# Kernel tuning notes

Measured on AMD Instinct MI355X. Metric: run time of the kernel, lower is better.

Reference implementation:

```python
"""Hybrid post-norm (DeepNorm) decoder layer with two parallel causal token mixers and a
product-key expert-retrieval channel mixer.

Inputs:
  x : (BATCH, SEQ, D_MODEL) float32 residual stream
  p : (DEPTH, BATCH, SEQ, 256) float32 per-layer input embeddings
  plus all learned parameters (see setup_inputs).
Output: (BATCH, SEQ, D_MODEL).

Per layer l:
  proj = h @ W_in[l]  -> [q | f | i | g | v_pool | gate_a | gate_b]
  y_a  = HGRN2(q, f, i, g) @ W_a          (gated linear recurrence, state expansion, chunkwise)
  y_b  = MultiScalePool(v_pool)           (causal trailing means over 2/4/8/16, minus token, per-group map, scale)
  h    = LN1(alpha*h + (sig(gate_a)*y_a + sig(gate_b)*y_b) @ W_out)
  h    = LN2(alpha*h + PEER(h) + sig(h @ W_pg) * (p[l] @ W_pp))
"""
import jax, jax.numpy as jnp
from jax import lax
import numpy as np

D_MODEL = 1024
BATCH = 8
SEQ = 4096
DEPTH = 1

HG_HEADS = 8
HG_DK = 128
HG_DV = 128
HG_WIDTH = HG_HEADS * HG_DK
HG_CHUNK = 32
POOL_WINDOWS = (2, 4, 8, 16)
POOL_GROUPS = 4
POOL_GROUP = 128
POOL_WIDTH = POOL_GROUPS * POOL_GROUP
POOL_OUT_GROUP = D_MODEL // POOL_GROUPS
MAX_WIN = 16
IN_WIDTHS = (HG_WIDTH, HG_WIDTH, HG_WIDTH, HG_WIDTH, POOL_WIDTH, D_MODEL, D_MODEL)
IN_COLS = sum(IN_WIDTHS)
IN_SPLITS = tuple(int(s) for s in np.cumsum(IN_WIDTHS)[:-1])
PEER_HEADS = 8
PEER_NKEYS = 128
PEER_EXPERTS = PEER_NKEYS * PEER_NKEYS
PEER_QDIM = 256
PEER_HALF = PEER_QDIM // 2
PEER_TOPK = 16
PEER_TOKEN_BLOCK = 128
PLE_DIM = 256
ALPHA = (2.0 * DEPTH) ** 0.25
BETA = (8.0 * DEPTH) ** -0.25
LN_EPS = 1e-5
RMS_EPS = 1e-6


def layer_norm(x, g, b):
    xf = x.astype(jnp.float32)
    mu = jnp.mean(xf, axis=-1, keepdims=True)
    var = jnp.mean(jnp.square(xf - mu), axis=-1, keepdims=True)
    return ((xf - mu) * lax.rsqrt(var + LN_EPS) * g + b).astype(x.dtype)


def hgrn2_mixer(q, f_logit, i, g, lb, norm_g):
    """q, f_logit, i, g: (B, S, HG_WIDTH); lb: (HG_WIDTH,); norm_g: (HG_DV,).
    S_t = diag(f_t) S_{t-1} + (1 - f_t) i_t^T ; o_t = S_t^T q_t, chunkwise."""
    B, S, _ = q.shape
    f32 = jnp.float32
    nc = S // HG_CHUNK
    f = lb + (1.0 - lb) * jax.nn.sigmoid(f_logit.astype(f32))
    k = 1.0 - f
    logf = jnp.log(f)

    def heads(t, d):
        return t.reshape(B, nc, HG_CHUNK, HG_HEADS, d).transpose(0, 3, 1, 2, 4)

    qh = heads(jax.nn.silu(q.astype(f32)) * (HG_DK ** -0.5), HG_DK)
    kh = heads(k, HG_DK)
    vh = heads(i.astype(f32), HG_DV)
    bh = jnp.cumsum(heads(logf, HG_DK), axis=3)
    q_dec = qh * jnp.exp(bh)
    k_inv = kh * jnp.exp(-bh)
    causal = jnp.tril(jnp.ones((HG_CHUNK, HG_CHUNK), dtype=bool))
    scores = jnp.where(causal, jnp.einsum('bhncd,bhnsd->bhncs', q_dec, k_inv), 0.0)
    o_intra = jnp.einsum('bhncs,bhnse->bhnce', scores, vh)
    b_last = bh[:, :, :, -1:, :]
    k_end = kh * jnp.exp(b_last - bh)
    d_state = jnp.einsum('bhncd,bhnce->nbhde', k_end, vh)
    chunk_decay = jnp.exp(b_last[:, :, :, 0, :]).transpose(2, 0, 1, 3)

    def step(state, inp):
        dec, ds = inp
        return dec[..., None] * state + ds, state

    s0 = jnp.zeros((B, HG_HEADS, HG_DK, HG_DV), f32)
    _, s_in = lax.scan(step, s0, (chunk_decay, d_state))
    o_inter = jnp.einsum('bhncd,nbhde->bhnce', q_dec, s_in)
    o = (o_intra + o_inter).transpose(0, 2, 3, 1, 4).reshape(B, S, HG_HEADS, HG_DV)
    o = o * lax.rsqrt(jnp.mean(jnp.square(o), axis=-1, keepdims=True) + RMS_EPS) * norm_g
    o = o.reshape(B, S, HG_HEADS * HG_DV) * jax.nn.silu(g.astype(f32))
    return o.astype(q.dtype)


def pool_mixer(v, w_grp, scale):
    """v: (B, S, POOL_WIDTH); w_grp: (4, 128, 256); scale: (D_MODEL,). Causal trailing means."""
    B, S, _ = v.shape
    vf = v.astype(jnp.float32)
    c = jnp.pad(jnp.cumsum(vf, axis=1), ((0, 0), (MAX_WIN, 0), (0, 0)))
    pos = jnp.arange(S)
    outs = []
    for gi, w in enumerate(POOL_WINDOWS):
        lo, hi = gi * POOL_GROUP, (gi + 1) * POOL_GROUP
        wsum = c[:, MAX_WIN:, lo:hi] - c[:, MAX_WIN - w:MAX_WIN - w + S, lo:hi]
        cnt = jnp.minimum(pos + 1, w).astype(jnp.float32)[None, :, None]
        outs.append(wsum / cnt - vf[:, :, lo:hi])
    pooled = jnp.stack(outs, axis=2).astype(v.dtype)
    y = jnp.einsum('bsgc,gco->bsgo', pooled, w_grp).reshape(B, S, D_MODEL)
    return y * scale


def peer_ffn(x, w_query, sub_keys, u_tab, v_tab):
    """x: (B,S,D); w_query: (D, H*QDIM); sub_keys: (H, 2, NKEYS, HALF); u_tab, v_tab: (N, D)."""
    B, S, D = x.shape
    q = (x @ w_query).reshape(B, S, PEER_HEADS, 2, PEER_HALF)
    sc = jnp.einsum('bshpk,hpnk->bshpn', q, sub_keys).astype(jnp.float32)
    top_v, top_i = lax.top_k(sc, PEER_TOPK)
    cand = top_v[..., 0, :, None] + top_v[..., 1, None, :]
    cand = cand.reshape(B, S, PEER_HEADS, PEER_TOPK * PEER_TOPK)
    best_v, best_pos = lax.top_k(cand, PEER_TOPK)
    i1 = jnp.take_along_axis(top_i[..., 0, :], best_pos // PEER_TOPK, axis=-1)
    i2 = jnp.take_along_axis(top_i[..., 1, :], best_pos % PEER_TOPK, axis=-1)
    expert = i1 * PEER_NKEYS + i2
    gate = jax.nn.softmax(best_v, axis=-1).astype(x.dtype)
    nb = (B * S) // PEER_TOKEN_BLOCK
    hk = PEER_HEADS * PEER_TOPK
    xb = x.reshape(nb, PEER_TOKEN_BLOCK, D)
    eb = expert.reshape(nb, PEER_TOKEN_BLOCK, hk)
    gb = gate.reshape(nb, PEER_TOKEN_BLOCK, hk)

    def block(args):
        xt, et, gt = args
        u = u_tab[et]
        act = jax.nn.gelu(jnp.einsum('td,tkd->tk', xt, u), approximate=False) * gt
        return jnp.einsum('tk,tkd->td', act, v_tab[et])

    y = lax.map(block, (xb, eb, gb))
    return y.reshape(B, S, D)


def setup_inputs(seed: int = 0) -> dict:
    key = jax.random.key(seed)
    ks = jax.random.split(key, 24)
    nrm = jax.random.normal
    f32 = jnp.float32
    L = DEPTH
    return {
        "x": nrm(ks[0], (BATCH, SEQ, D_MODEL), f32),
        "p": nrm(ks[1], (DEPTH, BATCH, SEQ, PLE_DIM), f32),
        "ln0_g": 1.0 + 0.02 * nrm(ks[2], (D_MODEL,), f32),
        "ln0_b": 0.02 * nrm(ks[3], (D_MODEL,), f32),
        "w_in": nrm(ks[4], (L, D_MODEL, IN_COLS), f32) * D_MODEL ** -0.5,
        "hg_lb": 1.0 + 0.1 * nrm(ks[5], (DEPTH + 1, HG_WIDTH), f32),
        "hg_norm_g": 1.0 + 0.02 * nrm(ks[6], (L, HG_DV), f32),
        "w_hg_branch": nrm(ks[7], (L, HG_WIDTH, D_MODEL), f32) * (BETA * HG_WIDTH ** -0.5),
        "pool_w": nrm(ks[8], (L, POOL_GROUPS, POOL_GROUP, POOL_OUT_GROUP), f32) * (BETA * POOL_GROUP ** -0.5),
        "pool_scale": 1.0 + 0.1 * nrm(ks[9], (L, D_MODEL), f32),
        "w_out": nrm(ks[10], (L, D_MODEL, D_MODEL), f32) * (BETA * D_MODEL ** -0.5),
        "ln1_g": 1.0 + 0.02 * nrm(ks[11], (L, D_MODEL), f32),
        "ln1_b": 0.02 * nrm(ks[12], (L, D_MODEL), f32),
        "w_query": nrm(ks[13], (L, D_MODEL, PEER_HEADS * PEER_QDIM), f32) * D_MODEL ** -0.5,
        "sub_keys": nrm(ks[14], (L, PEER_HEADS, 2, PEER_NKEYS, PEER_HALF), f32) * PEER_HALF ** -0.5,
        "u_tab": nrm(ks[15], (L, PEER_EXPERTS, D_MODEL), f32) * D_MODEL ** -0.5,
        "v_tab": nrm(ks[16], (L, PEER_EXPERTS, D_MODEL), f32) * (BETA * PEER_HEADS ** -0.5),
        "w_ple_gate": nrm(ks[17], (L, D_MODEL, D_MODEL), f32) * D_MODEL ** -0.5,
        "w_ple_proj": nrm(ks[18], (L, PLE_DIM, D_MODEL), f32) * (BETA * PLE_DIM ** -0.5),
        "ln2_g": 1.0 + 0.02 * nrm(ks[19], (L, D_MODEL), f32),
        "ln2_b": 0.02 * nrm(ks[20], (L, D_MODEL), f32),
    }


def reference(x, p, ln0_g, ln0_b, w_in, hg_lb, hg_norm_g, w_hg_branch, pool_w, pool_scale,
              w_out, ln1_g, ln1_b, w_query, sub_keys, u_tab, v_tab, w_ple_gate, w_ple_proj,
              ln2_g, ln2_b):
    h = layer_norm(x, ln0_g, ln0_b)
    lb_all = jnp.cumsum(jax.nn.softmax(hg_lb.astype(jnp.float32), axis=0), axis=0)
    for l in range(DEPTH):
        proj = h @ w_in[l]
        q, f_logit, i_val, g_out, v_pool, gate_a, gate_b = jnp.split(proj, IN_SPLITS, axis=-1)
        y_a = hgrn2_mixer(q, f_logit, i_val, g_out, lb_all[l], hg_norm_g[l]) @ w_hg_branch[l]
        y_b = pool_mixer(v_pool, pool_w[l], pool_scale[l])
        mix = jax.nn.sigmoid(gate_a) * y_a + jax.nn.sigmoid(gate_b) * y_b
        h = layer_norm(ALPHA * h + mix @ w_out[l], ln1_g[l], ln1_b[l])
        ple = jax.nn.sigmoid(h @ w_ple_gate[l]) * (p[l] @ w_ple_proj[l])
        ffn = peer_ffn(h, w_query[l], sub_keys[l], u_tab[l], v_tab[l])
        h = layer_norm(ALPHA * h + ffn + ple, ln2_g[l], ln2_b[l])
    return h
```

## Files before the change

### kernel.hip

```cpp
#include <hip/hip_runtime.h>
#include <cstdio>
#include <cstdint>

#ifndef MK_ONE_LAUNCH
#define MK_ONE_LAUNCH 1
#endif

#define LAS __attribute__((address_space(3)))
#define GAS __attribute__((address_space(1)))
typedef unsigned short bf16_t;
typedef short bf16x8 __attribute__((ext_vector_type(8)));
typedef float f32x4 __attribute__((ext_vector_type(4)));
typedef float f32x2 __attribute__((ext_vector_type(2)));
typedef unsigned u32x4 __attribute__((ext_vector_type(4)));
typedef unsigned u32x2 __attribute__((ext_vector_type(2)));

constexpr int BATCH = 8, SEQ = 4096, T = BATCH * SEQ, D = 1024;
constexpr int NPROJ = 6656;
constexpr int NEXP = 16384;
constexpr float ALPHA = 1.189207115002721f;
constexpr float LN_EPS = 1e-5f, RMS_EPS = 1e-6f;
constexpr int NWAVES = 8;

constexpr size_t MiB = 1u << 20;
constexpr size_t WS_CTL = 0, CTL_ZERO_BYTES = 1 * MiB;
constexpr size_t WS_OML = 1 * MiB;
constexpr size_t WS_ST0 = 1 * MiB + 65536;
constexpr size_t WS_WIN = 2 * MiB;
constexpr size_t WS_WA = 15 * MiB;
constexpr size_t WS_WOUT = 17 * MiB;
constexpr size_t WS_WPGQ = 19 * MiB;
constexpr size_t WS_WPP = 25 * MiB;
constexpr size_t WS_WPOOL = 25 * MiB + 512 * 1024;
constexpr size_t WS_SK = 26 * MiB;
constexpr size_t WS_PB = 27 * MiB;
constexpr size_t WS_UT = 43 * MiB;
constexpr size_t WS_VT = 59 * MiB;
constexpr size_t WS_US = 75 * MiB, WS_VS = 75 * MiB + 65536;
constexpr size_t WS_XN = 108 * MiB;
constexpr size_t WS_QS = 172 * MiB, WS_KK = 236 * MiB, WS_VI = 300 * MiB, WS_SG = 364 * MiB;
constexpr size_t WS_VP = 428 * MiB, WS_PL = 460 * MiB;
constexpr size_t WS_END = 492 * MiB;
constexpr size_t WS_OG = WS_XN, WS_YB = WS_QS, WS_MIX = WS_KK, WS_PP = WS_VI, WS_H1B = WS_SG, WS_QRY = WS_QS;
constexpr size_t WS_IDX = WS_VP, WS_GATE = WS_VP + 16 * MiB;
constexpr size_t WS_USG = WS_PL;

constexpr int RING_BYTES = 131072;
constexpr int LDSCTL_OFF = RING_BYTES, MISC_OFF = LDSCTL_OFF + 320;
constexpr int LDS_BYTES = 147456;

__device__ __forceinline__ unsigned f2bf(float f) { unsigned u = __builtin_bit_cast(unsigned, f); return (u + 0x7fffu + ((u >> 16) & 1u)) >> 16; }
__device__ __forceinline__ unsigned pk2(float lo, float hi) { return f2bf(lo) | (f2bf(hi) << 16); }
__device__ __forceinline__ float bflo(unsigned w) { return __builtin_bit_cast(float, w << 16); }
__device__ __forceinline__ float bfhi(unsigned w) { return __builtin_bit_cast(float, w & 0xffff0000u); }
typedef __bf16 bf16x2_t __attribute__((ext_vector_type(2)));
__device__ __forceinline__ unsigned cvt_pk_bf16(float lo, float hi) { bf16x2_t v; v[0] = (__bf16)lo; v[1] = (__bf16)hi; return __builtin_bit_cast(unsigned, v); }
__device__ __forceinline__ float sigmoidf_(float x) { return __builtin_amdgcn_rcpf(1.0f + __expf(-x)); }
__device__ __forceinline__ float wave_sum(float v) {
#pragma unroll
    for (int o = 1; o < 64; o <<= 1) v += __shfl_xor(v, o);
    return v;
// ... 390 lines not shown
          const float mean = wave_sum(s) * (1.f / D); float s2 = 0.f;
#pragma unroll
          for (int j = 0; j < 4; ++j) { v[j] = v[j] - mean; s2 += (v[j][0] * v[j][0] + v[j][1] * v[j][1]) + (v[j][2] * v[j][2] + v[j][3] * v[j][3]); }
          const float rstd = 1.f / sqrtf(wave_sum(s2) * (1.f / D) + LN_EPS);
          if (F.lane == 0) { st[2 * (size_t)m] = mean; st[2 * (size_t)m + 1] = rstd; }
          GAS u32x2* o8 = (GAS u32x2*)(XN + (size_t)m * D) + F.lane;
#pragma unroll
          for (int j = 0; j < 4; ++j) { const f32x4 gg = ((const GAS f32x4*)g0)[64 * j + F.lane], bb = ((const GAS f32x4*)b0)[64 * j + F.lane];
              const f32x4 h = v[j] * rstd * gg + bb; u32x2 o; o.x = pk2(h[0], h[1]); o.y = pk2(h[2], h[3]); o8[64 * j] = o; }
      } }
}

constexpr int HG_QD = 0, HG_KI = 8704, HG_KET = 17408, HG_VT = 25600, HG_DEC = 33792, HG_SEG = 34304, HG_PART = 38400;
__device__ __forceinline__ int hg_toff(int row, int slot) { return row * 64 + ((slot ^ ((row >> 1) & 7)) << 3); }
__device__ __forceinline__ float xrow16_sum(float x) {
    const auto s_ = __builtin_amdgcn_permlane16_swap(__builtin_bit_cast(unsigned, x), __builtin_bit_cast(unsigned, x), false, false);
    const unsigned s0 = s_[0], s1 = s_[1]; x = __builtin_bit_cast(float, s0) + __builtin_bit_cast(float, s1);
    const auto t_ = __builtin_amdgcn_permlane32_swap(__builtin_bit_cast(unsigned, x), __builtin_bit_cast(unsigned, x), false, false);
    const unsigned t0 = t_[0], t1 = t_[1]; return __builtin_bit_cast(float, t0) + __builtin_bit_cast(float, t1);
}
__device__ __forceinline__ bf16x8 mk_frag(unsigned a, unsigned b, unsigned c, unsigned d) { const u32x4 v = {a, b, c, d}; return __builtin_bit_cast(bf16x8, v); }
__device__ __forceinline__ bf16x8 ld_frag2(const LAS unsigned char* p0, const LAS unsigned char* p1) { const u32x2 a = *(const LAS u32x2*)p0, b = *(const LAS u32x2*)p1; return mk_frag(a.x, a.y, b.x, b.y); }
#define MFMA16(A_, B_, C_) __builtin_amdgcn_mfma_f32_16x16x32_bf16((A_), (B_), (C_), 0, 0, 0)
__device__ __forceinline__ void hgrn_unit(Frame& F, const Args& a, int unit) {
    unsigned char* ws = a.ws;
    const bf16_t* Qs = (const bf16_t*)(ws + WS_QS); const bf16_t* Kk = (const bf16_t*)(ws + WS_KK); const bf16_t* Vi = (const bf16_t*)(ws + WS_VI); const bf16_t* SG = (const bf16_t*)(ws + WS_SG);
    bf16_t* OG = (bf16_t*)(ws + WS_OG);
    const int b = unit >> 3, h = unit & 7, lane = F.lane, w = F.wave, r = lane & 15, q = lane >> 4, cp = lane;
    LAS unsigned char* L = F.lds;
    const f32x4 ngv = *(const GAS f32x4*)(a.in[6] + 16 * w + 4 * q);
    f32x4 S[8];
#pragma unroll
    for (int t = 0; t < 8; ++t) S[t] = (f32x4){0.f, 0.f, 0.f, 0.f};
    f32x4 O[2]; O[0] = O[1] = (f32x4){0.f, 0.f, 0.f, 0.f};
    u32x2 sgc[2], sgn[2]; sgc[0] = sgc[1] = sgn[0] = sgn[1] = (u32x2){0u, 0u};
    unsigned rq[4], rk[4], rv[4];
    const size_t tb = (size_t)b * SEQ;
    {
        const size_t g0 = (tb + 4 * w) * 1024 + h * 128 + 2 * cp;
#pragma unroll
        for (int i = 0; i < 4; ++i) { rq[i] = *(const GAS unsigned*)(Qs + g0 + (size_t)i * 1024); rk[i] = *(const GAS unsigned*)(Kk + g0 + (size_t)i * 1024); rv[i] = *(const GAS unsigned*)(Vi + g0 + (size_t)i * 1024); }
#pragma unroll
        for (int ct = 0; ct < 2; ++ct) sgn[ct] = *(const GAS u32x2*)(SG + (tb + 16 * ct + r) * 1024 + h * 128 + 16 * w + 4 * q);
    }
    for (int n = 0; n <= SEQ / 32; ++n) {
        const bool live = n < SEQ / 32;
        const size_t t0 = tb + (size_t)n * 32;
        float kv[4][2], qv[4][2], vv[4][2], cum[4][2];
        if (live) {
#pragma unroll
            for (int i = 0; i < 4; ++i) { kv[i][0] = bflo(rk[i]); kv[i][1] = bfhi(rk[i]); qv[i][0] = bflo(rq[i]); qv[i][1] = bfhi(rq[i]); vv[i][0] = bflo(rv[i]); vv[i][1] = bfhi(rv[i]); }
#pragma unroll
            for (int e = 0; e < 2; ++e) { float c_ = 0.f;
#pragma unroll
                for (int i = 0; i < 4; ++i) { c_ += __logf(1.0f - kv[i][e]); cum[i][e] = c_; } }
            *(LAS f32x2*)(L + HG_SEG + (w * 128 + 2 * cp) * 4) = (f32x2){cum[3][0], cum[3][1]};
            if (n + 1 < SEQ / 32) {
                const size_t g0 = (t0 + 32 + 4 * w) * 1024 + h * 128 + 2 * cp;
#pragma unroll
                for (int i = 0; i < 4; ++i) { rq[i] = *(const GAS unsigned*)(Qs + g0 + (size_t)i * 1024); rk[i] = *(const GAS unsigned*)(Kk + g0 + (size_t)i * 1024); rv[i] = *(const GAS unsigned*)(Vi + g0 + (size_t)i * 1024); }
            }
        }
        __syncthreads();
        if (n > 0) {
            const size_t tp = t0 - 32;
#pragma unroll
            for (int ct = 0; ct < 2; ++ct) { float tot = 0.f;
#pragma unroll
                for (int ww = 0; ww < 8; ++ww) tot += *(const LAS float*)(L + HG_PART + (ww * 32 + 16 * ct + r) * 4);
                const float rstd = 1.0f / sqrtf(tot * (1.0f / 128.0f) + RMS_EPS);
                const f32x4 sg = {bflo(sgc[ct].x), bfhi(sgc[ct].x), bflo(sgc[ct].y), bfhi(sgc[ct].y)};
                const f32x4 o = O[ct] * rstd * ngv * sg;
                u32x2 pk; pk.x = cvt_pk_bf16(o[0], o[1]); pk.y = cvt_pk_bf16(o[2], o[3]);
                *(GAS u32x2*)(OG + (tp + 16 * ct + r) * 1024 + h * 128 + 16 * w + 4 * q) = pk; }
        }
        if (!live) break;
        sgc[0] = sgn[0]; sgc[1] = sgn[1];
        if (n + 1 < SEQ / 32) {
#pragma unroll
            for (int ct = 0; ct < 2; ++ct) sgn[ct] = *(const GAS u32x2*)(SG + (t0 + 32 + 16 * ct + r) * 1024 + h * 128 + 16 * w + 4 * q);
        }
        {
            float pre[2] = {0.f, 0.f}, tot[2] = {0.f, 0.f};
#pragma unroll
            for (int s_ = 0; s_ < 8; ++s_) { const f32x2 v = *(const LAS f32x2*)(L + HG_SEG + (s_ * 128 + 2 * cp) * 4); tot[0] += v.x; tot[1] += v.y; if (s_ < w) { pre[0] += v.x; pre[1] += v.y; } }
            float dec[2] = {__expf(tot[0]), __expf(tot[1])};
            if (w == 0) *(LAS f32x2*)(L + HG_DEC + 2 * cp * 4) = (f32x2){dec[0], dec[1]};
            float ke[4][2];
#pragma unroll
            for (int i = 0; i < 4; ++i) { float qd[2], ki[2];
#pragma unroll
                for (int e = 0; e < 2; ++e) { const float eb = __expf(pre[e] + cum[i][e]), ieb = __builtin_amdgcn_rcpf(eb); qd[e] = qv[i][e] * eb; ki[e] = kv[i][e] * ieb; ke[i][e] = ki[e] * dec[e]; }
                *(LAS unsigned*)(L + HG_QD + (4 * w + i) * 272 + 4 * cp) = cvt_pk_bf16(qd[0], qd[1]);
                *(LAS unsigned*)(L + HG_KI + (4 * w + i) * 272 + 4 * cp) = cvt_pk_bf16(ki[0], ki[1]); }
#pragma unroll
            for (int e = 0; e < 2; ++e) { const int row = 2 * cp + e;
                *(LAS u32x2*)(L + HG_KET + hg_toff(row, w)) = (u32x2){cvt_pk_bf16(ke[0][e], ke[1][e]), cvt_pk_bf16(ke[2][e], ke[3][e])};
                *(LAS u32x2*)(L + HG_VT + hg_toff(row, w)) = (u32x2){cvt_pk_bf16(vv[0][e], vv[1][e]), cvt_pk_bf16(vv[2][e], vv[3][e])}; }
        }
        __syncthreads();
        {
            f32x4 X00 = {0.f, 0.f, 0.f, 0.f}, X01 = X00, X11 = X00;
#pragma unroll
            for (int kk = 0; kk < 4; ++kk) {
                const bf16x8 ka0 = *(const LAS bf16x8*)(L + HG_KI + r * 272 + 64 * kk + 16 * q), ka1 = *(const LAS bf16x8*)(L + HG_KI + (16 + r) * 272 + 64 * kk + 16 * q);
                const bf16x8 qb0 = *(const LAS bf16x8*)(L + HG_QD + r * 272 + 64 * kk + 16 * q), qb1 = *(const LAS bf16x8*)(L + HG_QD + (16 + r) * 272 + 64 * kk + 16 * q);
                X00 = MFMA16(ka0, qb0, X00); X01 = MFMA16(ka0, qb1, X01); X11 = MFMA16(ka1, qb1, X11);
            }
#pragma unroll
            for (int i = 0; i < 4; ++i) { const bool keep = (4 * q + i) <= r; X00[i] = keep ? X00[i] : 0.f; X11[i] = keep ? X11[i] : 0.f; }
            const bf16x8 xb0 = mk_frag(cvt_pk_bf16(X00[0], X00[1]), cvt_pk_bf16(X00[2], X00[3]), 0u, 0u);
            const bf16x8 xb1 = mk_frag(cvt_pk_bf16(X01[0], X01[1]), cvt_pk_bf16(X01[2], X01[3]), cvt_pk_bf16(X11[0], X11[1]), cvt_pk_bf16(X11[2], X11[3]));
            const int vrow = 16 * w + r;
            const bf16x8 va = ld_frag2(L + HG_VT + hg_toff(vrow, q), L + HG_VT + hg_toff(vrow, 4 + q));
            O[0] = MFMA16(va, xb0, ((f32x4){0.f, 0.f, 0.f, 0.f})); O[1] = MFMA16(va, xb1, ((f32x4){0.f, 0.f, 0.f, 0.f}));
#pragma unroll
            for (int kk = 0; kk < 4; ++kk) {
                const bf16x8 sa = mk_frag(cvt_pk_bf16(S[2 * kk][0], S[2 * kk][1]), cvt_pk_bf16(S[2 * kk][2], S[2 * kk][3]), cvt_pk_bf16(S[2 * kk + 1][0], S[2 * kk + 1][1]), cvt_pk_bf16(S[2 * kk + 1][2], S[2 * kk + 1][3]));
                const bf16x8 qb0 = ld_frag2(L + HG_QD + r * 272 + 64 * kk + 8 * q, L + HG_QD + r * 272 + 64 * kk + 32 + 8 * q);
                const bf16x8 qb1 = ld_frag2(L + HG_QD + (16 + r) * 272 + 64 * kk + 8 * q, L + HG_QD + (16 + r) * 272 + 64 * kk + 32 + 8 * q);
                O[0] = MFMA16(sa, qb0, O[0]); O[1] = MFMA16(sa, qb1, O[1]);
            }
            const bf16x8 vb = ld_frag2(L + HG_VT + hg_toff(vrow, 2 * q), L + HG_VT + hg_toff(vrow, 2 * q + 1));
#pragma unroll
            for (int t = 0; t < 8; ++t) {
                const f32x4 dc = *(const LAS f32x4*)(L + HG_DEC + (16 * t + 4 * q) * 4);
                const int krow = 16 * t + r;
                const bf16x8 ka = ld_frag2(L + HG_KET + hg_toff(krow, 2 * q), L + HG_KET + hg_toff(krow, 2 * q + 1));
                S[t] = MFMA16(ka, vb, S[t] * dc);
            }
#pragma unroll
            for (int ct = 0; ct < 2; ++ct) { const float ss = xrow16_sum((O[ct][0] * O[ct][0] + O[ct][1] * O[ct][1]) + (O[ct][2] * O[ct][2] + O[ct][3] * O[ct][3]));
                if (q == 0) *(LAS float*)(L + HG_PART + (w * 32 + 16 * ct + r) * 4) = ss; }
        }
    }
    __syncthreads();
}
__device__ __forceinline__ void pool_prep(Frame& F, const Args& a, size_t gtid, size_t nthr) {
    const bf16_t* VP = (const bf16_t*)(a.ws + WS_VP); bf16_t* PL = (bf16_t*)(a.ws + WS_PL);
    for (size_t item = gtid; item < (size_t)T * 64; item += nthr) {
        const int t = (int)(item >> 6), c8 = (int)(item & 63) * 8, gi = c8 >> 7, w = 2 << gi, pos = t & (SEQ - 1), cnt = (pos + 1 < w) ? pos + 1 : w;
        f32x4 s0 = {0.f, 0.f, 0.f, 0.f}, s1 = {0.f, 0.f, 0.f, 0.f}, c0, c1;
        for (int j = 0; j < cnt; ++j) { const u32x4 r = *(const GAS u32x4*)(VP + (size_t)(t - j) * 512 + c8); f32x4 a0, a1; pg8::unpack8(r, a0, a1); s0 += a0; s1 += a1; if (j == 0) { c0 = a0; c1 = a1; } }
        const float inv = 1.0f / (float)cnt;
        *(GAS u32x4*)(PL + (size_t)t * 512 + c8) = pg8::pack8(s0 * inv - c0, s1 * inv - c1);
    }
}

__device__ __forceinline__ void phase_ln1(Frame& F, const Args& a) {
    float* R1 = a.out; bf16_t* H1b = (bf16_t*)(a.ws + WS_H1B); const float* g1 = a.in[11]; const float* b1 = a.in[12];
    const int gw = F.vcu * NWAVES + F.wave, NGW = F.G * NWAVES;
    for (int m = gw; m < T; m += NGW) {
        GAS f32x4* xr = (GAS f32x4*)(R1 + (size_t)m * D) + F.lane;
        f32x4 v[4]; float s = 0.f;
#pragma unroll
        for (int j = 0; j < 4; ++j) { v[j] = xr[64 * j]; s += (v[j][0] + v[j][1]) + (v[j][2] + v[j][3]); }
        const float mean = wave_sum(s) * (1.f / D); float s2 = 0.f;
#pragma unroll
        for (int j = 0; j < 4; ++j) { v[j] = v[j] - mean; s2 += (v[j][0] * v[j][0] + v[j][1] * v[j][1]) + (v[j][2] * v[j][2] + v[j][3] * v[j][3]); }
        const float rstd = 1.f / sqrtf(wave_sum(s2) * (1.f / D) + LN_EPS);
        GAS u32x2* o8 = (GAS u32x2*)(H1b + (size_t)m * D) + F.lane;
#pragma unroll
        for (int j = 0; j < 4; ++j) { const f32x4 gg = ((const GAS f32x4*)g1)[64 * j + F.lane], bb = ((const GAS f32x4*)b1)[64 * j + F.lane];
            const f32x4 h = v[j] * rstd * gg + bb; xr[64 * j] = h; u32x2 o; o.x = pk2(h[0], h[1]); o.y = pk2(h[2], h[3]); o8[64 * j] = o; }
    }
}

typedef float f32x16 __attribute__((ext_vector_type(16)));
// ... 119 lines not shown
    const int gw = F.vcu * NWAVES + F.wave, NGW = F.G * NWAVES, lane = F.lane;
    for (int t = gw; t < T; t += NGW) {
        const int id0 = IDX[(size_t)t * 128 + lane], id1 = IDX[(size_t)t * 128 + 64 + lane];
        const float gt0 = GATE[(size_t)t * 128 + lane], gt1 = GATE[(size_t)t * 128 + 64 + lane];
        const float us0 = USG[(size_t)t * 128 + lane], us1 = USG[(size_t)t * 128 + 64 + lane];
        const GAS f32x4* hp = (const GAS f32x4*)(H + (size_t)t * D) + lane * 4;
        f32x4 hv[4]; float mx = 0.f;
#pragma unroll
        for (int i = 0; i < 4; ++i) { hv[i] = hp[i];
#pragma unroll
            for (int c = 0; c < 4; ++c) mx = fmaxf(mx, __builtin_fabsf(hv[i][c])); }
#pragma unroll
        for (int o = 1; o < 64; o <<= 1) mx = fmaxf(mx, __shfl_xor(mx, o));
        const float sh = mx > 0.f ? mx * (1.0f / 127.0f) : 1.0f, ish = 1.0f / sh;
        int hq[4];
#pragma unroll
        for (int i = 0; i < 4; ++i) { unsigned wq = 0u;
#pragma unroll
            for (int c = 0; c < 4; ++c) { const int qi = (int)__builtin_rintf(hv[i][c] * ish); wq |= (unsigned)(qi & 0xFF) << (8 * c); }
            hq[i] = (int)wq; }
        float acc[16]; float csum = 0.f;
#pragma unroll
        for (int i = 0; i < 16; ++i) acc[i] = 0.f;
        GStage st[8];
#define G_LOAD(S_, idv, kk) do { _Pragma("unroll") for (int j_ = 0; j_ < 2; ++j_) { const int e_ = __builtin_amdgcn_readlane(idv, (kk) + j_); \
            st[S_].u[j_] = *((const GAS u32x4*)(UQ + (size_t)e_ * 1024) + lane); st[S_].v[j_] = *((const GAS u32x4*)(VQ + (size_t)e_ * 1024) + lane); } } while (0)
#define G_COMP(S_, gtv, usv, kk) do { float d_[2]; _Pragma("unroll") for (int j_ = 0; j_ < 2; ++j_) { int x_ = 0; \
            _Pragma("unroll") for (int c_ = 0; c_ < 4; ++c_) x_ = __builtin_amdgcn_sdot4((int)st[S_].u[j_][c_], hq[c_], x_, false); d_[j_] = (float)x_; } \
            const auto sw_ = __builtin_amdgcn_permlane32_swap(__builtin_bit_cast(unsigned, d_[0]), __builtin_bit_cast(unsigned, d_[1]), false, false); \
            const unsigned sw0_ = sw_[0], sw1_ = sw_[1]; float x_ = __builtin_bit_cast(float, sw0_) + __builtin_bit_cast(float, sw1_); \
            const auto s16_ = __builtin_amdgcn_permlane16_swap(__builtin_bit_cast(unsigned, x_), __builtin_bit_cast(unsigned, x_), false, false); \
            const unsigned s160_ = s16_[0], s161_ = s16_[1]; x_ = __builtin_bit_cast(float, s160_) + __builtin_bit_cast(float, s161_); \
            x_ += dppf<0x128>(x_); x_ += dppf<0x141>(x_); x_ += dppf<0x4E>(x_); x_ += dppf<0xB1>(x_); \
            const float g0_ = __builtin_bit_cast(float, __builtin_amdgcn_readlane(__builtin_bit_cast(int, gtv), (kk))), g1_ = __builtin_bit_cast(float, __builtin_amdgcn_readlane(__builtin_bit_cast(int, gtv), (kk) + 1)); \
            const float u0_ = __builtin_bit_cast(float, __builtin_amdgcn_readlane(__builtin_bit_cast(int, usv), (kk))), u1_ = __builtin_bit_cast(float, __builtin_amdgcn_readlane(__builtin_bit_cast(int, usv), (kk) + 1)); \
            const float act_ = gelu1(x_ * sh * (lane < 32 ? u0_ : u1_)) * (lane < 32 ? g0_ : g1_); \
            const float a0_ = __builtin_bit_cast(float, __builtin_amdgcn_readlane(__builtin_bit_cast(int, act_), 0)), a1_ = __builtin_bit_cast(float, __builtin_amdgcn_readlane(__builtin_bit_cast(int, act_), 32)); \
            csum += a0_ + a1_; \
            _Pragma("unroll") for (int c_ = 0; c_ < 4; ++c_) { const unsigned w0_ = st[S_].v[0][c_], w1_ = st[S_].v[1][c_]; \
                acc[4 * c_ + 0] += a0_ * (float)(w0_ & 0xFFu); acc[4 * c_ + 1] += a0_ * (float)((w0_ >> 8) & 0xFFu); acc[4 * c_ + 2] += a0_ * (float)((w0_ >> 16) & 0xFFu); acc[4 * c_ + 3] += a0_ * (float)(w0_ >> 24); \
                acc[4 * c_ + 0] += a1_ * (float)(w1_ & 0xFFu); acc[4 * c_ + 1] += a1_ * (float)((w1_ >> 8) & 0xFFu); acc[4 * c_ + 2] += a1_ * (float)((w1_ >> 16) & 0xFFu); acc[4 * c_ + 3] += a1_ * (float)(w1_ >> 24); } } while (0)
#pragma unroll
        for (int hh = 0; hh < 2; ++hh) {
            const int idv = hh ? id1 : id0; const float gtv = hh ? gt1 : gt0, usv = hh ? us1 : us0;
            G_LOAD(0, idv, 0); G_LOAD(1, idv, 2); G_LOAD(2, idv, 4); G_LOAD(3, idv, 6); G_LOAD(4, idv, 8); G_LOAD(5, idv, 10); G_LOAD(6, idv, 12);
            for (int k = 0; k < 64; k += 16) {
                G_LOAD(7, idv, k + 14); G_COMP(0, gtv, usv, k);
                if (k + 16 < 64) G_LOAD(0, idv, k + 16);
                G_COMP(1, gtv, usv, k + 2);
                if (k + 16 < 64) G_LOAD(1, idv, k + 18);
                G_COMP(2, gtv, usv, k + 4);
                if (k + 16 < 64) G_LOAD(2, idv, k + 20);
                G_COMP(3, gtv, usv, k + 6);
                if (k + 16 < 64) G_LOAD(3, idv, k + 22);
                G_COMP(4, gtv, usv, k + 8);
                if (k + 16 < 64) G_LOAD(4, idv, k + 24);
                G_COMP(5, gtv, usv, k + 10);
                if (k + 16 < 64) G_LOAD(5, idv, k + 26);
                G_COMP(6, gtv, usv, k + 12);
                if (k + 16 < 64) G_LOAD(6, idv, k + 28);
                G_COMP(7, gtv, usv, k + 14);
            }
        }
#undef G_LOAD
#undef G_COMP
        const GAS u32x4* pp = (const GAS u32x4*)(PLE + (size_t)t * D) + lane * 2;
        const u32x4 pa = pp[0], pb = pp[1];
        f32x4 p[4]; pg8::unpack8(pa, p[0], p[1]); pg8::unpack8(pb, p[2], p[3]);
        const float off = 128.0f * csum;
        f32x4 r[4];
#pragma unroll
        for (int i = 0; i < 4; ++i) r[i] = hv[i] * ALPHA + ((f32x4){acc[4 * i], acc[4 * i + 1], acc[4 * i + 2], acc[4 * i + 3]} - off) + p[i];
        float s = 0.f;
#pragma unroll
        for (int i = 0; i < 4; ++i) s += (r[i][0] + r[i][1]) + (r[i][2] + r[i][3]);
        const float mean = wave_sum(s) * (1.f / D); float s2 = 0.f;
#pragma unroll
        for (int i = 0; i < 4; ++i) { r[i] = r[i] - mean; s2 += (r[i][0] * r[i][0] + r[i][1] * r[i][1]) + (r[i][2] * r[i][2] + r[i][3] * r[i][3]); }
        const float rstd = 1.f / sqrtf(wave_sum(s2) * (1.f / D) + LN_EPS);
        const GAS f32x4* gp = (const GAS f32x4*)g2 + lane * 4; const GAS f32x4* bp = (const GAS f32x4*)b2 + lane * 4;
        GAS f32x4* op = (GAS f32x4*)(OUTP + (size_t)t * D) + lane * 4;
#pragma unroll
        for (int i = 0; i < 4; ++i) op[i] = r[i] * rstd * gp[i] + bp[i];
    }
// ... 16 lines not shown
    XcdBarrier bar; bar.bar = (unsigned*)(F.ctl + CW_BAR); bar.x = 0; bar.st = nullptr;
    if (one) bar = xcd_barrier_post((unsigned*)(F.ctl + CW_BAR), F.MISC + 8);
#ifndef PH_MASK
#define PH_MASK 0xFFFF
#endif
#define IN(k) (((PH_MASK >> (k)) & 1) && lo <= (k) && (k) < hi)
#define SEAM(k) do { if (IN(k) && IN((k) + 1)) xcd_barrier(bar); } while (0)
#ifndef REP_MASK
#define REP_MASK 0
#define REP_N 1
#endif
#define REPS(k) for (int rep_ = (((REP_MASK >> (k)) & 1) ? REP_N : 1); rep_ > 0; --rep_)
    bf16_t* const GA = (bf16_t*)args.out; bf16_t* const GB = (bf16_t*)args.out + (size_t)T * 1024;

    if (IN(0)) REPS(0) { phase_prologue(F, args); SEAM(0); }
    if (IN(1)) REPS(1) {
        pg8::Gemm g{(const bf16_t*)(ws + WS_XN), (const bf16_t*)(ws + WS_WIN), T, NPROJ, 1024, 1024, 1024, 0, 0};
        pg8::StaticOrder S; S.init(T, NPROJ, F.G, (int)blockIdx.x);
        pg8::EpiProj E{(bf16_t*)(ws + WS_QS), (bf16_t*)(ws + WS_KK), (bf16_t*)(ws + WS_VI), (bf16_t*)(ws + WS_SG), (bf16_t*)(ws + WS_VP), GA, GB, (const float*)(ws + WS_OML)};
        pg8::gemm_phase<pg8::EpiProj>(F.lds, g, S, E);
        SEAM(1);
    }
    if (IN(2)) REPS(2) {
        const int nh = F.G > 64 ? 64 : F.G;
        if ((int)blockIdx.x < nh) { for (int u = blockIdx.x; u < 64; u += nh) hgrn_unit(F, args, u); }
        if (F.G <= 64) pool_prep(F, args, (size_t)blockIdx.x * 512 + F.tid, (size_t)F.G * 512);
        else if ((int)blockIdx.x >= 64) pool_prep(F, args, (size_t)(blockIdx.x - 64) * 512 + F.tid, (size_t)(F.G - 64) * 512);
        SEAM(2);
    }
    if (IN(3)) REPS(3) {
        { pg8::Gemm g{(const bf16_t*)(ws + WS_PL), (const bf16_t*)(ws + WS_WPOOL), T, 1024, 256, 512, 256, 1, 256};
          pg8::StaticOrder S; S.init(T, 1024, F.G, (int)blockIdx.x);
          pg8::EpiYB E{(bf16_t*)(ws + WS_YB), GB, args.in[9]};
          pg8::gemm_phase<pg8::EpiYB>(F.lds, g, S, E); }
        { pg8::Gemm g{(const bf16_t*)(ws + WS_OG), (const bf16_t*)(ws + WS_WA), T, 1024, 1024, 1024, 1024, 0, 0};
          pg8::StaticOrder S; S.init(T, 1024, F.G, (int)blockIdx.x);
          pg8::EpiMix E{(bf16_t*)(ws + WS_MIX), GA, (const bf16_t*)(ws + WS_YB)};
          pg8::gemm_phase<pg8::EpiMix>(F.lds, g, S, E); }
        { pg8::Gemm g{(const bf16_t*)(ws + WS_PB), (const bf16_t*)(ws + WS_WPP), T, 1024, 256, 256, 256, 0, 0};
          pg8::StaticOrder S; S.init(T, 1024, F.G, (int)blockIdx.x);
          pg8::EpiPlain E{(bf16_t*)(ws + WS_PP), 1024};
          pg8::gemm_phase<pg8::EpiPlain>(F.lds, g, S, E); }
        SEAM(3);
    }
    if (IN(4)) REPS(4) {
        pg8::Gemm g{(const bf16_t*)(ws + WS_MIX), (const bf16_t*)(ws + WS_WOUT), T, 1024, 1024, 1024, 1024, 0, 0};
        pg8::StaticOrder S; S.init(T, 1024, F.G, (int)blockIdx.x);
        pg8::EpiR1 E{args.out, args.in[0], (const float*)(ws + WS_ST0), args.in[2], args.in[3]};
        pg8::gemm_phase<pg8::EpiR1>(F.lds, g, S, E);
        SEAM(4);
// ... 40 lines not shown
```

Before: 2.825 ms.

## Split HGRN2 recurrence into sequence segments with a state-passing pass

Splits each HGRN2 (batch, head) unit's 128 chunks into 4 sequence segments. A first pass runs only the state and decay update for segments 0-2, writing each segment's final local state and total log-decay to workspace. After a grid barrier, a full pass rebuilds each segment's starting state from the earlier summaries and computes outputs. This raises HGRN parallelism from 64 blocks to 256 at the cost of redundant state work, an extra grid barrier and state traffic through global memory. It also specializes the pool prep per window with unrolled loads and shrinks the PEER gather pipeline from 8 to 4 stages.

```diff
diff --git a/kernel.hip b/kernel.hip
--- a/kernel.hip
+++ b/kernel.hip
@@ -37,6 +37,7 @@
 constexpr size_t WS_UT = 43 * MiB;
 constexpr size_t WS_VT = 59 * MiB;
 constexpr size_t WS_US = 75 * MiB, WS_VS = 75 * MiB + 65536;
+constexpr size_t WS_LST = 76 * MiB, WS_DLG = 92 * MiB;
 constexpr size_t WS_XN = 108 * MiB;
 constexpr size_t WS_QS = 172 * MiB, WS_KK = 236 * MiB, WS_VI = 300 * MiB, WS_SG = 364 * MiB;
 constexpr size_t WS_VP = 428 * MiB, WS_PL = 460 * MiB;
@@ -473,29 +474,38 @@
 __device__ __forceinline__ bf16x8 mk_frag(unsigned a, unsigned b, unsigned c, unsigned d) { const u32x4 v = {a, b, c, d}; return __builtin_bit_cast(bf16x8, v); }
 __device__ __forceinline__ bf16x8 ld_frag2(const LAS unsigned char* p0, const LAS unsigned char* p1) { const u32x2 a = *(const LAS u32x2*)p0, b = *(const LAS u32x2*)p1; return mk_frag(a.x, a.y, b.x, b.y); }
 #define MFMA16(A_, B_, C_) __builtin_amdgcn_mfma_f32_16x16x32_bf16((A_), (B_), (C_), 0, 0, 0)
-__device__ __forceinline__ void hgrn_unit(Frame& F, const Args& a, int unit) {
+#define HG_BAR() do { asm volatile("s_waitcnt lgkmcnt(0)" ::: "memory"); __builtin_amdgcn_s_barrier(); asm volatile("" ::: "memory"); } while (0)
+constexpr int HG_SEGS = 4, HG_NCH = SEQ / 32 / HG_SEGS;
+template <bool FULL>
+__device__ __forceinline__ void hgrn_unit(Frame& F, const Args& a, int unit, int seg) {
     unsigned char* ws = a.ws;
     const bf16_t* Qs = (const bf16_t*)(ws + WS_QS); const bf16_t* Kk = (const bf16_t*)(ws + WS_KK); const bf16_t* Vi = (const bf16_t*)(ws + WS_VI); const bf16_t* SG = (const bf16_t*)(ws + WS_SG);
-    bf16_t* OG = (bf16_t*)(ws + WS_OG);
+    bf16_t* OG = (bf16_t*)(ws + WS_OG); float* LST = (float*)(ws + WS_LST); float* DLG = (float*)(ws + WS_DLG);
     const int b = unit >> 3, h = unit & 7, lane = F.lane, w = F.wave, r = lane & 15, q = lane >> 4, cp = lane;
     LAS unsigned char* L = F.lds;
     const f32x4 ngv = *(const GAS f32x4*)(a.in[6] + 16 * w + 4 * q);
     f32x4 S[8];
 #pragma unroll
     for (int t = 0; t < 8; ++t) S[t] = (f32x4){0.f, 0.f, 0.f, 0.f};
+    if (FULL) {
+        for (int j = 0; j < seg; ++j) { const float* Lj = LST + ((size_t)(unit * HG_SEGS + j) * 8 + w) * 2048; const float* Dj = DLG + (size_t)(unit * HG_SEGS + j) * 128;
+#pragma unroll
+            for (int t = 0; t < 8; ++t) { const f32x4 dl = *(const GAS f32x4*)(Dj + 16 * t + 4 * q);
+#pragma unroll
+                for (int i = 0; i < 4; ++i) S[t][i] = __expf(dl[i]) * S[t][i] + Lj[(t * 4 + i) * 64 + lane]; } }
+    }
     f32x4 O[2]; O[0] = O[1] = (f32x4){0.f, 0.f, 0.f, 0.f};
-    u32x2 sgc[2], sgn[2]; sgc[0] = sgc[1] = sgn[0] = sgn[1] = (u32x2){0u, 0u};
+    u32x2 sgc[2]; sgc[0] = sgc[1] = (u32x2){0u, 0u};
+    float dlog[2] = {0.f, 0.f};
     unsigned rq[4], rk[4], rv[4];
-    const size_t tb = (size_t)b * SEQ;
+    const size_t tb = (size_t)b * SEQ + (size_t)seg * HG_NCH * 32;
     {
         const size_t g0 = (tb + 4 * w) * 1024 + h * 128 + 2 * cp;
 #pragma unroll
-        for (int i = 0; i < 4; ++i) { rq[i] = *(const GAS unsigned*)(Qs + g0 + (size_t)i * 1024); rk[i] = *(const GAS unsigned*)(Kk + g0 + (size_t)i * 1024); rv[i] = *(const GAS unsigned*)(Vi + g0 + (size_t)i * 1024); }
-#pragma unroll
-        for (int ct = 0; ct < 2; ++ct) sgn[ct] = *(const GAS u32x2*)(SG + (tb + 16 * ct + r) * 1024 + h * 128 + 16 * w + 4 * q);
-    }
-    for (int n = 0; n <= SEQ / 32; ++n) {
-        const bool live = n < SEQ / 32;
+        for (int i = 0; i < 4; ++i) { rq[i] = FULL ? *(const GAS unsigned*)(Qs + g0 + (size_t)i * 1024) : 0u; rk[i] = *(const GAS unsigned*)(Kk + g0 + (size_t)i * 1024); rv[i] = *(const GAS unsigned*)(Vi + g0 + (size_t)i * 1024); }
+    }
+    for (int n = 0; n <= HG_NCH; ++n) {
+        const bool live = n < HG_NCH;
         const size_t t0 = tb + (size_t)n * 32;
         float kv[4][2], qv[4][2], vv[4][2], cum[4][2];
         if (live) {
@@ -506,14 +516,14 @@
 #pragma unroll
                 for (int i = 0; i < 4; ++i) { c_ += __logf(1.0f - kv[i][e]); cum[i][e] = c_; } }
             *(LAS f32x2*)(L + HG_SEG + (w * 128 + 2 * cp) * 4) = (f32x2){cum[3][0], cum[3][1]};
-            if (n + 1 < SEQ / 32) {
+            if (n + 1 < HG_NCH) {
                 const size_t g0 = (t0 + 32 + 4 * w) * 1024 + h * 128 + 2 * cp;
 #pragma unroll
-                for (int i = 0; i < 4; ++i) { rq[i] = *(const GAS unsigned*)(Qs + g0 + (size_t)i * 1024); rk[i] = *(const GAS unsigned*)(Kk + g0 + (size_t)i * 1024); rv[i] = *(const GAS unsigned*)(Vi + g0 + (size_t)i * 1024); }
+                for (int i = 0; i < 4; ++i) { if (FULL) rq[i] = *(const GAS unsigned*)(Qs + g0 + (size_t)i * 1024); rk[i] = *(const GAS unsigned*)(Kk + g0 + (size_t)i * 1024); rv[i] = *(const GAS unsigned*)(Vi + g0 + (size_t)i * 1024); }
             }
         }
-        __syncthreads();
-        if (n > 0) {
+        HG_BAR();
+        if (FULL && n > 0) {
             const size_t tp = t0 - 32;
 #pragma unroll
             for (int ct = 0; ct < 2; ++ct) { float tot = 0.f;
@@ -526,15 +536,15 @@
                 *(GAS u32x2*)(OG + (tp + 16 * ct + r) * 1024 + h * 128 + 16 * w + 4 * q) = pk; }
         }
         if (!live) break;
-        sgc[0] = sgn[0]; sgc[1] = sgn[1];
-        if (n + 1 < SEQ / 32) {
-#pragma unroll
-            for (int ct = 0; ct < 2; ++ct) sgn[ct] = *(const GAS u32x2*)(SG + (t0 + 32 + 16 * ct + r) * 1024 + h * 128 + 16 * w + 4 * q);
+        if (FULL) {
+#pragma unroll
+            for (int ct = 0; ct < 2; ++ct) sgc[ct] = *(const GAS u32x2*)(SG + (t0 + 16 * ct + r) * 1024 + h * 128 + 16 * w + 4 * q);
         }
         {
             float pre[2] = {0.f, 0.f}, tot[2] = {0.f, 0.f};
 #pragma unroll
             for (int s_ = 0; s_ < 8; ++s_) { const f32x2 v = *(const LAS f32x2*)(L + HG_SEG + (s_ * 128 + 2 * cp) * 4); tot[0] += v.x; tot[1] += v.y; if (s_ < w) { pre[0] += v.x; pre[1] += v.y; } }
+            dlog[0] += tot[0]; dlog[1] += tot[1];
             float dec[2] = {__expf(tot[0]), __expf(tot[1])};
             if (w == 0) *(LAS f32x2*)(L + HG_DEC + 2 * cp * 4) = (f32x2){dec[0], dec[1]};
             float ke[4][2];
@@ -542,35 +552,37 @@
             for (int i = 0; i < 4; ++i) { float qd[2], ki[2];
 #pragma unroll
                 for (int e = 0; e < 2; ++e) { const float eb = __expf(pre[e] + cum[i][e]), ieb = __builtin_amdgcn_rcpf(eb); qd[e] = qv[i][e] * eb; ki[e] = kv[i][e] * ieb; ke[i][e] = ki[e] * dec[e]; }
-                *(LAS unsigned*)(L + HG_QD + (4 * w + i) * 272 + 4 * cp) = cvt_pk_bf16(qd[0], qd[1]);
-                *(LAS unsigned*)(L + HG_KI + (4 * w + i) * 272 + 4 * cp) = cvt_pk_bf16(ki[0], ki[1]); }
+                if (FULL) { *(LAS unsigned*)(L + HG_QD + (4 * w + i) * 272 + 4 * cp) = cvt_pk_bf16(qd[0], qd[1]);
+                            *(LAS unsigned*)(L + HG_KI + (4 * w + i) * 272 + 4 * cp) = cvt_pk_bf16(ki[0], ki[1]); } }
 #pragma unroll
             for (int e = 0; e < 2; ++e) { const int row = 2 * cp + e;
                 *(LAS u32x2*)(L + HG_KET + hg_toff(row, w)) = (u32x2){cvt_pk_bf16(ke[0][e], ke[1][e]), cvt_pk_bf16(ke[2][e], ke[3][e])};
                 *(LAS u32x2*)(L + HG_VT + hg_toff(row, w)) = (u32x2){cvt_pk_bf16(vv[0][e], vv[1][e]), cvt_pk_bf16(vv[2][e], vv[3][e])}; }
         }
-        __syncthreads();
+        HG_BAR();
         {
-            f32x4 X00 = {0.f, 0.f, 0.f, 0.f}, X01 = X00, X11 = X00;
-#pragma unroll
-            for (int kk = 0; kk < 4; ++kk) {
-                const bf16x8 ka0 = *(const LAS bf16x8*)(L + HG_KI + r * 272 + 64 * kk + 16 * q), ka1 = *(const LAS bf16x8*)(L + HG_KI + (16 + r) * 272 + 64 * kk + 16 * q);
-                const bf16x8 qb0 = *(const LAS bf16x8*)(L + HG_QD + r * 272 + 64 * kk + 16 * q), qb1 = *(const LAS bf16x8*)(L + HG_QD + (16 + r) * 272 + 64 * kk + 16 * q);
-                X00 = MFMA16(ka0, qb0, X00); X01 = MFMA16(ka0, qb1, X01); X11 = MFMA16(ka1, qb1, X11);
-            }
-#pragma unroll
-            for (int i = 0; i < 4; ++i) { const bool keep = (4 * q + i) <= r; X00[i] = keep ? X00[i] : 0.f; X11[i] = keep ? X11[i] : 0.f; }
-            const bf16x8 xb0 = mk_frag(cvt_pk_bf16(X00[0], X00[1]), cvt_pk_bf16(X00[2], X00[3]), 0u, 0u);
-            const bf16x8 xb1 = mk_frag(cvt_pk_bf16(X01[0], X01[1]), cvt_pk_bf16(X01[2], X01[3]), cvt_pk_bf16(X11[0], X11[1]), cvt_pk_bf16(X11[2], X11[3]));
             const int vrow = 16 * w + r;
-            const bf16x8 va = ld_frag2(L + HG_VT + hg_toff(vrow, q), L + HG_VT + hg_toff(vrow, 4 + q));
-            O[0] = MFMA16(va, xb0, ((f32x4){0.f, 0.f, 0.f, 0.f})); O[1] = MFMA16(va, xb1, ((f32x4){0.f, 0.f, 0.f, 0.f}));
-#pragma unroll
-            for (int kk = 0; kk < 4; ++kk) {
-                const bf16x8 sa = mk_frag(cvt_pk_bf16(S[2 * kk][0], S[2 * kk][1]), cvt_pk_bf16(S[2 * kk][2], S[2 * kk][3]), cvt_pk_bf16(S[2 * kk + 1][0], S[2 * kk + 1][1]), cvt_pk_bf16(S[2 * kk + 1][2], S[2 * kk + 1][3]));
-                const bf16x8 qb0 = ld_frag2(L + HG_QD + r * 272 + 64 * kk + 8 * q, L + HG_QD + r * 272 + 64 * kk + 32 + 8 * q);
-                const bf16x8 qb1 = ld_frag2(L + HG_QD + (16 + r) * 272 + 64 * kk + 8 * q, L + HG_QD + (16 + r) * 272 + 64 * kk + 32 + 8 * q);
-                O[0] = MFMA16(sa, qb0, O[0]); O[1] = MFMA16(sa, qb1, O[1]);
+            if (FULL) {
+                f32x4 X00 = {0.f, 0.f, 0.f, 0.f}, X01 = X00, X11 = X00;
+#pragma unroll
+                for (int kk = 0; kk < 4; ++kk) {
+                    const bf16x8 ka0 = *(const LAS bf16x8*)(L + HG_KI + r * 272 + 64 * kk + 16 * q), ka1 = *(const LAS bf16x8*)(L + HG_KI + (16 + r) * 272 + 64 * kk + 16 * q);
+                    const bf16x8 qb0 = *(const LAS bf16x8*)(L + HG_QD + r * 272 + 64 * kk + 16 * q), qb1 = *(const LAS bf16x8*)(L + HG_QD + (16 + r) * 272 + 64 * kk + 16 * q);
+                    X00 = MFMA16(ka0, qb0, X00); X01 = MFMA16(ka0, qb1, X01); X11 = MFMA16(ka1, qb1, X11);
+                }
+#pragma unroll
+                for (int i = 0; i < 4; ++i) { const bool keep = (4 * q + i) <= r; X00[i] = keep ? X00[i] : 0.f; X11[i] = keep ? X11[i] : 0.f; }
+                const bf16x8 xb0 = mk_frag(cvt_pk_bf16(X00[0], X00[1]), cvt_pk_bf16(X00[2], X00[3]), 0u, 0u);
+                const bf16x8 xb1 = mk_frag(cvt_pk_bf16(X01[0], X01[1]), cvt_pk_bf16(X01[2], X01[3]), cvt_pk_bf16(X11[0], X11[1]), cvt_pk_bf16(X11[2], X11[3]));
+                const bf16x8 va = ld_frag2(L + HG_VT + hg_toff(vrow, q), L + HG_VT + hg_toff(vrow, 4 + q));
+                O[0] = MFMA16(va, xb0, ((f32x4){0.f, 0.f, 0.f, 0.f})); O[1] = MFMA16(va, xb1, ((f32x4){0.f, 0.f, 0.f, 0.f}));
+#pragma unroll
+                for (int kk = 0; kk < 4; ++kk) {
+                    const bf16x8 sa = mk_frag(cvt_pk_bf16(S[2 * kk][0], S[2 * kk][1]), cvt_pk_bf16(S[2 * kk][2], S[2 * kk][3]), cvt_pk_bf16(S[2 * kk + 1][0], S[2 * kk + 1][1]), cvt_pk_bf16(S[2 * kk + 1][2], S[2 * kk + 1][3]));
+                    const bf16x8 qb0 = ld_frag2(L + HG_QD + r * 272 + 64 * kk + 8 * q, L + HG_QD + r * 272 + 64 * kk + 32 + 8 * q);
+                    const bf16x8 qb1 = ld_frag2(L + HG_QD + (16 + r) * 272 + 64 * kk + 8 * q, L + HG_QD + (16 + r) * 272 + 64 * kk + 32 + 8 * q);
+                    O[0] = MFMA16(sa, qb0, O[0]); O[1] = MFMA16(sa, qb1, O[1]);
+                }
             }
             const bf16x8 vb = ld_frag2(L + HG_VT + hg_toff(vrow, 2 * q), L + HG_VT + hg_toff(vrow, 2 * q + 1));
 #pragma unroll
@@ -580,21 +592,40 @@
                 const bf16x8 ka = ld_frag2(L + HG_KET + hg_toff(krow, 2 * q), L + HG_KET + hg_toff(krow, 2 * q + 1));
                 S[t] = MFMA16(ka, vb, S[t] * dc);
             }
-#pragma unroll
-            for (int ct = 0; ct < 2; ++ct) { const float ss = xrow16_sum((O[ct][0] * O[ct][0] + O[ct][1] * O[ct][1]) + (O[ct][2] * O[ct][2] + O[ct][3] * O[ct][3]));
-                if (q == 0) *(LAS float*)(L + HG_PART + (w * 32 + 16 * ct + r) * 4) = ss; }
+            if (FULL) {
+#pragma unroll
+                for (int ct = 0; ct < 2; ++ct) { const float ss = xrow16_sum((O[ct][0] * O[ct][0] + O[ct][1] * O[ct][1]) + (O[ct][2] * O[ct][2] + O[ct][3] * O[ct][3]));
+                    if (q == 0) *(LAS float*)(L + HG_PART + (w * 32 + 16 * ct + r) * 4) = ss; }
+            }
         }
     }
+    if (!FULL) {
+        float* Lj = LST + ((size_t)(unit * HG_SEGS + seg) * 8 + w) * 2048;
+#pragma unroll
+        for (int t = 0; t < 8; ++t)
+#pragma unroll
+            for (int i = 0; i < 4; ++i) Lj[(t * 4 + i) * 64 + lane] = S[t][i];
+        if (w == 0) *(GAS f32x2*)(DLG + (size_t)(unit * HG_SEGS + seg) * 128 + 2 * cp) = (f32x2){dlog[0], dlog[1]};
+    }
     __syncthreads();
+}
+template <int W>
+__device__ __forceinline__ void pool_item(const bf16_t* VP, bf16_t* PL, int t, int c8) {
+    const int pos = t & (SEQ - 1), cnt = (pos + 1 < W) ? pos + 1 : W;
+    u32x4 raw[W];
+#pragma unroll
+    for (int j = 0; j < W; ++j) raw[j] = *(const GAS u32x4*)(VP + (size_t)(t - (j < cnt ? j : 0)) * 512 + c8);
+    f32x4 s0 = {0.f, 0.f, 0.f, 0.f}, s1 = s0, c0, c1;
+#pragma unroll
+    for (int j = 0; j < W; ++j) { f32x4 a0, a1; pg8::unpack8(raw[j], a0, a1); if (j == 0) { c0 = a0; c1 = a1; } if (j < cnt) { s0 += a0; s1 += a1; } }
+    const float inv = 1.0f / (float)cnt;
+    *(GAS u32x4*)(PL + (size_t)t * 512 + c8) = pg8::pack8(s0 * inv - c0, s1 * inv - c1);
 }
 __device__ __forceinline__ void pool_prep(Frame& F, const Args& a, size_t gtid, size_t nthr) {
     const bf16_t* VP = (const bf16_t*)(a.ws + WS_VP); bf16_t* PL = (bf16_t*)(a.ws + WS_PL);
-    for (size_t item = gtid; item < (size_t)T * 64; item += nthr) {
-        const int t = (int)(item >> 6), c8 = (int)(item & 63) * 8, gi = c8 >> 7, w = 2 << gi, pos = t & (SEQ - 1), cnt = (pos + 1 < w) ? pos + 1 : w;
-        f32x4 s0 = {0.f, 0.f, 0.f, 0.f}, s1 = {0.f, 0.f, 0.f, 0.f}, c0, c1;
-        for (int j = 0; j < cnt; ++j) { const u32x4 r = *(const GAS u32x4*)(VP + (size_t)(t - j) * 512 + c8); f32x4 a0, a1; pg8::unpack8(r, a0, a1); s0 += a0; s1 += a1; if (j == 0) { c0 = a0; c1 = a1; } }
-        const float inv = 1.0f / (float)cnt;
-        *(GAS u32x4*)(PL + (size_t)t * 512 + c8) = pg8::pack8(s0 * inv - c0, s1 * inv - c1);
+    for (size_t item = gtid; item < (size_t)T * 16; item += nthr) {
+        const int t = (int)(item >> 4), c = (int)(item & 15) * 8;
+        pool_item<2>(VP, PL, t, c); pool_item<4>(VP, PL, t, 128 + c); pool_item<8>(VP, PL, t, 256 + c); pool_item<16>(VP, PL, t, 384 + c);
     }
 }
 
@@ -760,7 +791,7 @@
         float acc[16]; float csum = 0.f;
 #pragma unroll
         for (int i = 0; i < 16; ++i) acc[i] = 0.f;
-        GStage st[8];
+        GStage st[4];
 #define G_LOAD(S_, idv, kk) do { _Pragma("unroll") for (int j_ = 0; j_ < 2; ++j_) { const int e_ = __builtin_amdgcn_readlane(idv, (kk) + j_); \
             st[S_].u[j_] = *((const GAS u32x4*)(UQ + (size_t)e_ * 1024) + lane); st[S_].v[j_] = *((const GAS u32x4*)(VQ + (size_t)e_ * 1024) + lane); } } while (0)
 #define G_COMP(S_, gtv, usv, kk) do { float d_[2]; _Pragma("unroll") for (int j_ = 0; j_ < 2; ++j_) { int x_ = 0; \
@@ -781,23 +812,15 @@
 #pragma unroll
         for (int hh = 0; hh < 2; ++hh) {
             const int idv = hh ? id1 : id0; const float gtv = hh ? gt1 : gt0, usv = hh ? us1 : us0;
-            G_LOAD(0, idv, 0); G_LOAD(1, idv, 2); G_LOAD(2, idv, 4); G_LOAD(3, idv, 6); G_LOAD(4, idv, 8); G_LOAD(5, idv, 10); G_LOAD(6, idv, 12);
-            for (int k = 0; k < 64; k += 16) {
-                G_LOAD(7, idv, k + 14); G_COMP(0, gtv, usv, k);
-                if (k + 16 < 64) G_LOAD(0, idv, k + 16);
+            G_LOAD(0, idv, 0); G_LOAD(1, idv, 2); G_LOAD(2, idv, 4);
+            for (int k = 0; k < 64; k += 8) {
+                G_LOAD(3, idv, k + 6); G_COMP(0, gtv, usv, k);
+                if (k + 8 < 64) G_LOAD(0, idv, k + 8);
                 G_COMP(1, gtv, usv, k + 2);
-                if (k + 16 < 64) G_LOAD(1, idv, k + 18);
+                if (k + 8 < 64) G_LOAD(1, idv, k + 10);
                 G_COMP(2, gtv, usv, k + 4);
-                if (k + 16 < 64) G_LOAD(2, idv, k + 20);
+                if (k + 8 < 64) G_LOAD(2, idv, k + 12);
                 G_COMP(3, gtv, usv, k + 6);
-                if (k + 16 < 64) G_LOAD(3, idv, k + 22);
-                G_COMP(4, gtv, usv, k + 8);
-                if (k + 16 < 64) G_LOAD(4, idv, k + 24);
-                G_COMP(5, gtv, usv, k + 10);
-                if (k + 16 < 64) G_LOAD(5, idv, k + 26);
-                G_COMP(6, gtv, usv, k + 12);
-                if (k + 16 < 64) G_LOAD(6, idv, k + 28);
-                G_COMP(7, gtv, usv, k + 14);
             }
         }
 #undef G_LOAD
@@ -860,10 +883,11 @@
         SEAM(1);
     }
     if (IN(2)) REPS(2) {
-        const int nh = F.G > 64 ? 64 : F.G;
-        if ((int)blockIdx.x < nh) { for (int u = blockIdx.x; u < 64; u += nh) hgrn_unit(F, args, u); }
-        if (F.G <= 64) pool_prep(F, args, (size_t)blockIdx.x * 512 + F.tid, (size_t)F.G * 512);
-        else if ((int)blockIdx.x >= 64) pool_prep(F, args, (size_t)(blockIdx.x - 64) * 512 + F.tid, (size_t)(F.G - 64) * 512);
+        for (int u = blockIdx.x; u < 256; u += F.G) { const int unit = u >> 2, seg = u & 3;
+            if (seg < 3) hgrn_unit<false>(F, args, unit, seg); }
+        { const int np = F.G >> 2; if ((blockIdx.x & 3) == 3 && np > 0) pool_prep(F, args, (size_t)(blockIdx.x >> 2) * 512 + F.tid, (size_t)np * 512); }
+        xcd_barrier(bar);
+        for (int u = blockIdx.x; u < 256; u += F.G) hgrn_unit<true>(F, args, u >> 2, u & 3);
         SEAM(2);
     }
     if (IN(3)) REPS(3) {
```

Measured after the change: 2.575 ms. 1.1x faster.
